# Kernel optimization log

Hardware: AMD Instinct MI355X
Metric: run time of the kernel (lower is better)

The kernel has to match this reference:

```python
import math
import jax
import jax.numpy as jnp
from jax import lax

D_MODEL = 1024
BATCH = 8
SEQ = 2048
DEPTH = 2

GRID_W = 64
CTX_LEN = 256
N_MIXERS = 2
N_MLA_LAYERS = (DEPTH + N_MIXERS - 1) // N_MIXERS
N_S5_LAYERS = DEPTH // N_MIXERS
EPS = 1e-6

MLA_HEADS = 16
QK_NOPE_DIM = 64
QK_ROPE_DIM = 32
V_HEAD_DIM = 64
Q_LORA_RANK = 256
KV_LORA_RANK = 128
MLA_WIDTH = MLA_HEADS * V_HEAD_DIM
QK_DIM = QK_NOPE_DIM + QK_ROPE_DIM
SOFTMAX_SCALE = QK_DIM ** -0.5
ROPE_THETA = 10000.0
Q_BLOCK = 128
MLA_IN_WIDTH = Q_LORA_RANK + KV_LORA_RANK + QK_ROPE_DIM + MLA_WIDTH

S5_WIDTH = D_MODEL
S5_GROUP = 16
S5_GROUPS = S5_WIDTH // S5_GROUP
S5_STATE = 64
DT_MIN = 0.001
DT_MAX = 0.1


def rmsnorm(x, g):
    xf = x.astype(jnp.float32)
    y = xf * lax.rsqrt(jnp.mean(xf * xf, axis=-1, keepdims=True) + EPS)
    return (y * g.astype(jnp.float32)).astype(x.dtype)


def grid_positions(L):
    rows = L // GRID_W
    row = jnp.repeat(jnp.arange(rows, dtype=jnp.int32), GRID_W)
    col = jnp.tile(jnp.arange(GRID_W, dtype=jnp.int32), rows)
    return row, col


def rope_1d(x, pos):
    d = x.shape[-1]
    inv = 1.0 / (ROPE_THETA ** (jnp.arange(0, d, 2, dtype=jnp.float32) / d))
    ang = pos.astype(jnp.float32)[:, None] * inv[None, :]
    cos = jnp.cos(ang)[:, None, :].astype(x.dtype)
    sin = jnp.sin(ang)[:, None, :].astype(x.dtype)
    x1, x2 = x[..., : d // 2], x[..., d // 2:]
    return jnp.concatenate([x1 * cos - x2 * sin, x1 * sin + x2 * cos], axis=-1)


def axial_rope(x, row, col):
    h = x.shape[-1] // 2
    return jnp.concatenate([rope_1d(x[..., :h], row), rope_1d(x[..., h:], col)], axis=-1)


def mla_project(h, w_in, q_norm, w_uq, kv_norm, w_ukv):
    B_, L, _ = h.shape
    p = h @ w_in
    o1 = Q_LORA_RANK
    o2 = o1 + KV_LORA_RANK
    o3 = o2 + QK_ROPE_DIM
    cq, ckv, kr, z = p[..., :o1], p[..., o1:o2], p[..., o2:o3], p[..., o3:]
    q = (rmsnorm(cq, q_norm) @ w_uq).reshape(B_, L, MLA_HEADS, QK_DIM)
    kv = (rmsnorm(ckv, kv_norm) @ w_ukv).reshape(B_, L, MLA_HEADS, QK_NOPE_DIM + V_HEAD_DIM)
    q_nope, q_rope = q[..., :QK_NOPE_DIM], q[..., QK_NOPE_DIM:]
    k_nope, v = kv[..., :QK_NOPE_DIM], kv[..., QK_NOPE_DIM:]
    return q_nope, q_rope, k_nope, kr[:, :, None, :], v, z


def mla_keys(k_nope, kr):
    kr_b = jnp.broadcast_to(kr, k_nope.shape[:-1] + (QK_ROPE_DIM,))
    return jnp.concatenate([k_nope, kr_b], axis=-1)


def attend(q, k, v):
    s = jnp.einsum('bqhd,bkhd->bhqk', q.astype(jnp.float32), k.astype(jnp.float32)) * SOFTMAX_SCALE
    p = jax.nn.softmax(s, axis=-1)
    return jnp.einsum('bhqk,bkhd->bqhd', p, v.astype(jnp.float32)).astype(v.dtype)


def mla_mixer(h_lat, h_ctx, need_ctx, w_in, q_norm, w_uq, kv_norm, w_ukv, w_out):
    B_, L, _ = h_lat.shape
    Lc = h_ctx.shape[1]
    row, col = grid_positions(L)
    qn_l, qr_l, kn_l, kr_l, v_l, z_l = mla_project(h_lat, w_in, q_norm, w_uq, kv_norm, w_ukv)
    qn_c, qr_c, kn_c, kr_c, v_c, z_c = mla_project(h_ctx, w_in, q_norm, w_uq, kv_norm, w_ukv)
    q_lat = jnp.concatenate([qn_l, axial_rope(qr_l, row, col)], axis=-1)
    k_lat = mla_keys(kn_l, axial_rope(kr_l, row, col))
    k_ctx = mla_keys(kn_c, kr_c)
    k_all = jnp.concatenate([k_ctx, k_lat], axis=1)
    v_all = jnp.concatenate([v_c, v_l], axis=1)
    nb = L // Q_BLOCK
    qb = jnp.transpose(q_lat.reshape(B_, nb, Q_BLOCK, MLA_HEADS, QK_DIM), (1, 0, 2, 3, 4))
    ob = lax.map(lambda qq: attend(qq, k_all, v_all), qb)
    o_lat = jnp.transpose(ob, (1, 0, 2, 3, 4)).reshape(B_, L, MLA_WIDTH)
    out_lat = (o_lat * jax.nn.silu(z_l)) @ w_out
    out_ctx = None
    if need_ctx:
        q_ctx = jnp.concatenate([qn_c, qr_c], axis=-1)
        o_ctx = attend(q_ctx, k_ctx, v_c).reshape(B_, Lc, MLA_WIDTH)
        out_ctx = (o_ctx * jax.nn.silu(z_c)) @ w_out
    return out_lat, out_ctx


def s5_discretise(a_re, a_im, log_step, b_re, b_im):
    dt = jnp.exp(log_step.astype(jnp.float32))[:, None]
    ar = a_re.astype(jnp.float32)
    ai = a_im.astype(jnp.float32)
    mag = jnp.exp(ar * dt)
    lb_re = mag * jnp.cos(ai * dt)
    lb_im = mag * jnp.sin(ai * dt)
    den = ar * ar + ai * ai
    nr = lb_re - 1.0
    f_re = ((nr * ar + lb_im * ai) / den)[..., None]
    f_im = ((lb_im * ar - nr * ai) / den)[..., None]
    br = b_re.astype(jnp.float32)
    bi = b_im.astype(jnp.float32)
    bb_re = f_re * br - f_im * bi
    bb_im = f_re * bi + f_im * br
    return lb_re, lb_im, bb_re, bb_im


def linear_recurrence_combine(e1, e2):
    a1r, a1i, b1r, b1i = e1
    a2r, a2i, b2r, b2i = e2
    return (a2r * a1r - a2i * a1i,
            a2r * a1i + a2i * a1r,
            a2r * b1r - a2i * b1i + b2r,
            a2r * b1i + a2i * b1r + b2i)


def s5_scan(u, disc, c_re, c_im, s0, reverse):
    lb_re, lb_im, bb_re, bb_im = disc
    L = u.shape[1]
    bu_re = jnp.einsum('blgc,gpc->blgp', u, bb_re)
    bu_im = jnp.einsum('blgc,gpc->blgp', u, bb_im)
    if s0 is not None:
        s0r, s0i = s0
        idx = L - 1 if reverse else 0
        bu_re = bu_re.at[:, idx].add(lb_re * s0r - lb_im * s0i)
        bu_im = bu_im.at[:, idx].add(lb_re * s0i + lb_im * s0r)
    a_re = jnp.broadcast_to(lb_re, (1, L) + lb_re.shape)
    a_im = jnp.broadcast_to(lb_im, (1, L) + lb_im.shape)
    _, _, s_re, s_im = lax.associative_scan(
        linear_recurrence_combine, (a_re, a_im, bu_re, bu_im), reverse=reverse, axis=1)
    y = (jnp.einsum('blgp,gcp->blgc', s_re, c_re.astype(jnp.float32))
         - jnp.einsum('blgp,gcp->blgc', s_im, c_im.astype(jnp.float32)))
    fin = (s_re[:, 0], s_im[:, 0]) if reverse else (s_re[:, -1], s_im[:, -1])
    return y, fin


def s5_finish(y_ssm, u, z, d, w_glu, b_glu, w_out):
    B_, L, _ = u.shape
    y = y_ssm.reshape(B_, L, S5_WIDTH) + d.astype(jnp.float32) * u.astype(jnp.float32)
    y = jax.nn.gelu(y).astype(u.dtype)
    y = y * jax.nn.sigmoid(y @ w_glu + b_glu)
    return (y * jax.nn.silu(z)) @ w_out


def s5_mixer(h_lat, h_ctx, need_ctx, w_in, a_re, a_im, log_step, b_re, b_im, c_re, c_im,
             d, w_glu, b_glu, w_out):
    B_, L, _ = h_lat.shape
    Lc = h_ctx.shape[1]
    p_l = h_lat @ w_in
    p_c = h_ctx @ w_in
    u_l, z_l = p_l[..., :S5_WIDTH], p_l[..., S5_WIDTH:]
    u_c, z_c = p_c[..., :S5_WIDTH], p_c[..., S5_WIDTH:]
    g_l = u_l.astype(jnp.float32).reshape(B_, L, S5_GROUPS, S5_GROUP)
    g_c = u_c.astype(jnp.float32).reshape(B_, Lc, S5_GROUPS, S5_GROUP)
    y_l = jnp.zeros_like(g_l)
    y_c = jnp.zeros_like(g_c)
    for k, rev in enumerate((False, True)):
        disc = s5_discretise(a_re[k], a_im[k], log_step[k], b_re[k], b_im[k])
        yc_k, s_fin = s5_scan(g_c, disc, c_re[k], c_im[k], None, rev)
        yl_k, _ = s5_scan(g_l, disc, c_re[k], c_im[k], s_fin, rev)
        y_l = y_l + yl_k
        y_c = y_c + yc_k
    out_lat = s5_finish(y_l, u_l, z_l, d, w_glu, b_glu, w_out)
    out_ctx = s5_finish(y_c, u_c, z_c, d, w_glu, b_glu, w_out) if need_ctx else None
    return out_lat, out_ctx


def setup_inputs(seed: int = 0) -> dict:
    key = jax.random.key(seed)
    ks = jax.random.split(key, 32)

    def nrm(k, shape, scale):
        return jax.random.normal(k, shape, jnp.float32) * scale

    D, E = D_MODEL, MLA_WIDTH
    G, P, CH = S5_GROUPS, S5_STATE, S5_GROUP
    a_im_base = jnp.pi * jnp.arange(P, dtype=jnp.float32)
    return {
        'x': nrm(ks[0], (BATCH, SEQ, D), 1.0),
        'c': nrm(ks[1], (BATCH, D), 1.0),
        'ctx': nrm(ks[2], (BATCH, CTX_LEN, D), 1.0),
        'c_ctx': nrm(ks[3], (D,), 1.0),
        'ada_w': nrm(ks[4], (DEPTH, D, 3 * D), 0.5 * D ** -0.5),
        'ada_b': nrm(ks[5], (DEPTH, 3 * D), 0.01),
        'norm_g': 1.0 + nrm(ks[6], (DEPTH, D), 0.01),
        'mla_w_in': nrm(ks[7], (N_MLA_LAYERS, D, MLA_IN_WIDTH), D ** -0.5),
        'mla_q_norm': 1.0 + nrm(ks[8], (N_MLA_LAYERS, Q_LORA_RANK), 0.01),
        'mla_w_uq': nrm(ks[9], (N_MLA_LAYERS, Q_LORA_RANK, MLA_HEADS * QK_DIM), Q_LORA_RANK ** -0.5),
        'mla_kv_norm': 1.0 + nrm(ks[10], (N_MLA_LAYERS, KV_LORA_RANK), 0.01),
        'mla_w_ukv': nrm(ks[11], (N_MLA_LAYERS, KV_LORA_RANK, MLA_HEADS * (QK_NOPE_DIM + V_HEAD_DIM)),
                         KV_LORA_RANK ** -0.5),
        'mla_w_out': nrm(ks[12], (N_MLA_LAYERS, E, D), E ** -0.5),
        's5_w_in': nrm(ks[13], (N_S5_LAYERS, D, 2 * S5_WIDTH), D ** -0.5),
        's5_a_re': -0.5 + nrm(ks[14], (N_S5_LAYERS, 2, G, P), 0.01),
        's5_a_im': a_im_base + nrm(ks[15], (N_S5_LAYERS, 2, G, P), 0.01),
        's5_log_step': jax.random.uniform(ks[16], (N_S5_LAYERS, 2, G), jnp.float32,
                                          math.log(DT_MIN), math.log(DT_MAX)),
        's5_b_re': nrm(ks[17], (N_S5_LAYERS, 2, G, P, CH), (2 * CH) ** -0.5),
        's5_b_im': nrm(ks[18], (N_S5_LAYERS, 2, G, P, CH), (2 * CH) ** -0.5),
        's5_c_re': nrm(ks[19], (N_S5_LAYERS, 2, G, CH, P), P ** -0.5),
        's5_c_im': nrm(ks[20], (N_S5_LAYERS, 2, G, CH, P), P ** -0.5),
        's5_d': nrm(ks[21], (N_S5_LAYERS, S5_WIDTH), 1.0),
        's5_w_glu': nrm(ks[22], (N_S5_LAYERS, S5_WIDTH, S5_WIDTH), S5_WIDTH ** -0.5),
# ... rest of the reference not shown
```

## Files before the change

kernel.hip:

```cpp
#include <hip/hip_runtime.h>
#include <hip/hip_cooperative_groups.h>
#include <cstdio>
namespace cg = cooperative_groups;
#ifndef DUP
#define DUP 0
#endif
#ifndef USE_NAIVE
#define USE_NAIVE 0
#endif
#ifndef SINGLE_LAUNCH
#define SINGLE_LAUNCH 1
#endif

#define DI __device__ __forceinline__
typedef unsigned short bfr;

constexpr int D = 1024, NB = 8, SEQ = 2048, LC = 256, LALL = 2304;
constexpr int TOK = NB * LALL;
constexpr int NLAT = NB * SEQ;
constexpr int NH = 16, DQK = 96, DV = 64;
constexpr int NIN0 = 1440, NIN1 = 2048;
constexpr float EPS = 1e-6f;
constexpr float QSCALE = 0.10206207261596577f * 1.4426950408889634f;
constexpr int TC = 32;
constexpr int NCH = LALL / TC;
constexpr int NCHL = SEQ / TC;

enum { I_X = 0, I_C, I_CTX, I_CCTX, I_ADAW, I_ADAB, I_NORMG, I_WIN0, I_QNORM, I_WUQ, I_KVNORM, I_WUKV, I_WOUT0,
       I_WIN1, I_ARE, I_AIM, I_LOGSTEP, I_BRE, I_BIM, I_CRE, I_CIM, I_S5D, I_WGLU, I_BGLU, I_WOUT1, I_FINALG, N_INPUTS };

constexpr size_t al256(size_t x) { return (x + 255) & ~(size_t)255; }
constexpr size_t O_WT_IN0 = 0;
constexpr size_t O_WT_UQ = O_WT_IN0 + al256((size_t)NIN0 * 1024 * 2);
constexpr size_t O_WT_UKV = O_WT_UQ + al256((size_t)1536 * 256 * 2);
constexpr size_t O_WT_OUT0 = O_WT_UKV + al256((size_t)2048 * 128 * 2);
constexpr size_t O_WT_IN1 = O_WT_OUT0 + al256((size_t)1024 * 1024 * 2);
constexpr size_t O_WT_GLU = O_WT_IN1 + al256((size_t)2048 * 1024 * 2);
constexpr size_t O_WT_OUT1 = O_WT_GLU + al256((size_t)1024 * 1024 * 2);
constexpr size_t O_MOD = O_WT_OUT1 + al256((size_t)1024 * 1024 * 2);
constexpr size_t O_RS0 = O_MOD + al256((size_t)2 * 9 * 3072 * 4);
constexpr size_t O_PART1 = O_RS0 + al256((size_t)TOK * 4);
constexpr size_t O_PART2 = O_PART1 + al256((size_t)16 * TOK * 4);
constexpr size_t O_X1CTX = O_PART2 + al256((size_t)16 * NLAT * 4);
constexpr size_t O_KTAB = O_X1CTX + al256((size_t)NB * LC * 1024 * 4);
constexpr size_t O_WST = O_KTAB + al256((size_t)64 * 63 * 256 * 2);
constexpr size_t O_VOP = O_WST + al256((size_t)64 * 256 * 512 * 2);
constexpr size_t O_BAR = O_VOP + al256((size_t)64 * 512 * 256 * 2);
constexpr size_t BAR_BYTES = 3456 * 4;
constexpr size_t O_LAYER = O_BAR + al256(BAR_BYTES);
constexpr size_t O_PC = O_LAYER;
constexpr size_t O_SZ0 = O_PC + al256((size_t)TOK * 384 * 2);
constexpr size_t O_K = O_SZ0 + al256((size_t)TOK * 1024 * 2);
constexpr size_t O_VT = O_K + al256((size_t)NB * NH * LALL * 64 * 2);
constexpr size_t O_OG = O_VT + al256((size_t)NB * NH * DV * LALL * 2);
constexpr size_t O_KR = O_OG + al256((size_t)TOK * 1024 * 2);
constexpr size_t O_END0 = O_KR + al256((size_t)TOK * 32 * 2);
constexpr size_t O_H0 = O_OG;
constexpr size_t O_U2 = O_LAYER;
constexpr size_t O_SZ1 = O_U2 + al256((size_t)64 * TOK * 16 * 2);
constexpr size_t O_SLOC = O_SZ1 + al256((size_t)NLAT * 1024 * 2);
constexpr int SLOC_ROWS = 640;
constexpr size_t O_SIN = O_SLOC + al256((size_t)64 * SLOC_ROWS * 256 * 4);
constexpr size_t O_YG = O_SIN + al256((size_t)64 * (NB * NCHL) * 256 * 2);
constexpr size_t O_H1 = O_YG + al256((size_t)NLAT * 1024 * 2);
constexpr size_t O_END1 = O_H1 + al256((size_t)TOK * 1024 * 2);
constexpr size_t O_Y2 = O_SLOC;
constexpr size_t WS_NEED = (O_END0 > O_END1 ? O_END0 : O_END1);
static_assert(WS_NEED <= (size_t)256 * 1024 * 1024, "workspace too large");
static_assert((size_t)NB * NH * LALL * DQK * 2 <= (size_t)NLAT * 1024 * 4, "Q does not fit d_out");

struct Params {
  const float* in[N_INPUTS];
  float* out;
  char* ws;
  int prog[32];
  int nprog;
  int pad;
};

DI bfr f2bf(float x) {
  unsigned u = __float_as_uint(x);
  u += 0x7fffu + ((u >> 16) & 1u);
  return (bfr)(u >> 16);
}
typedef __bf16 bf2_t __attribute__((ext_vector_type(2)));
typedef float f2_t __attribute__((ext_vector_type(2)));
DI unsigned pk2(float a, float b) {
  f2_t v = {a, b};
  bf2_t r = __builtin_convertvector(v, bf2_t);
  return __builtin_bit_cast(unsigned, r);
}
DI int opaque_tid() {
  int t = threadIdx.x;
  asm volatile("" : "+v"(t));
  return t;
}
DI float bf2f(bfr b) { return __uint_as_float(((unsigned)b) << 16); }
DI float silu_f(float v) { return v / (1.f + __expf(-v)); }
DI float sigmoid_f(float v) { return 1.f / (1.f + __expf(-v)); }
DI float gelu_tanh(float v) {
  float u = 0.7978845608028654f * (v + 0.044715f * v * v * v);
  return 0.5f * v * (1.f + tanhf(u));
}
DI float wave_sum(float v) {
#pragma unroll
  for (int o = 32; o > 0; o >>= 1) v += __shfl_xor(v, o);
  return v;
}
DI float wave_max(float v) {
#pragma unroll
  for (int o = 32; o > 0; o >>= 1) v = fmaxf(v, __shfl_xor(v, o));
  return v;
}
DI const float* xrow0(const Params& p, int tok) {
  int b = tok / LALL, pos = tok - b * LALL;
  return pos < LC ? p.in[I_CTX] + ((size_t)(b * LC + pos)) * D : p.in[I_X] + ((size_t)(b * SEQ + pos - LC)) * D;
}
DI float* xrow1(const Params& p, int tok) {
  int b = tok / LALL, pos = tok - b * LALL;
  return pos < LC ? (float*)(p.ws + O_X1CTX) + ((size_t)(b * LC + pos)) * D : p.out + ((size_t)(b * SEQ + pos - LC)) * D;
}
DI const float* modrow(const Params& p, int layer, int tok) {
  int b = tok / LALL, pos = tok - b * LALL;
  int r = pos < LC ? 8 : b;
  return (const float*)(p.ws + O_MOD) + ((size_t)(layer * 9 + r)) * 3072;
}
DI void rope_cs(int fi, int posv, float& cs, float& sn) {
  float inv = __builtin_amdgcn_exp2f(-(float)fi * (13.287712379549449f / 8.f));
  float rev = (float)posv * inv * 0.15915494309189535f;
  rev -= floorf(rev);
  sn = __builtin_amdgcn_sinf(rev);
  cs = __builtin_amdgcn_cosf(rev);
}
DI float rope_apply(int j, float v, float vp, int lpos) {
  int posv = (j & 16) ? (lpos & 63) : (lpos >> 6);
  float cs, sn;
  rope_cs(j & 7, posv, cs, sn);
  return (j & 8) ? (vp * sn + v * cs) : (v * cs - vp * sn);
}

DI void s5_disc(const Params& p, int dir, int g, int pp, double& dt, double& ar, double& ai, float& fr, float& fi) {
  dt = exp((double)p.in[I_LOGSTEP][dir * 64 + g]);
  ar = (double)p.in[I_ARE][(dir * 64 + g) * 64 + pp];
  ai = (double)p.in[I_AIM][(dir * 64 + g) * 64 + pp];
  double mag = exp(ar * dt);
  double a = ai * dt;
  a -= 6.283185307179586 * rint(a * 0.15915494309189535);
// ... 23 lines not shown
DI void prep_transpose(const Params& p, int widx, int tile, char* smem) {
  const int tidx_ = opaque_tid();
  int K, N;
  size_t dst;
  const float* W;
  const float* scl = nullptr;
  switch (widx) {
    case 0: W = p.in[I_WIN0]; K = 1024; N = NIN0; dst = O_WT_IN0; break;
    case 1: W = p.in[I_WUQ]; K = 256; N = 1536; dst = O_WT_UQ; scl = p.in[I_QNORM]; break;
    case 2: W = p.in[I_WUKV]; K = 128; N = 2048; dst = O_WT_UKV; scl = p.in[I_KVNORM]; break;
    case 3: W = p.in[I_WOUT0]; K = 1024; N = 1024; dst = O_WT_OUT0; break;
    case 4: W = p.in[I_WIN1]; K = 1024; N = NIN1; dst = O_WT_IN1; break;
    case 5: W = p.in[I_WGLU]; K = 1024; N = 1024; dst = O_WT_GLU; break;
    default: W = p.in[I_WOUT1]; K = 1024; N = 1024; dst = O_WT_OUT1; break;
  }
  float (*t)[33] = (float (*)[33])smem;
  int ntn = N / 32;
  int kt = tile / ntn, nt = tile - kt * ntn;
  int tx = tidx_ & 31, ty = tidx_ >> 5;
  float v[16];
#pragma unroll
  for (int i = 0; i < 16; ++i) {
    int k = kt * 128 + ty + 8 * i, n = nt * 32 + tx;
    v[i] = W[(size_t)k * N + n];
  }
  if (scl) {
#pragma unroll
    for (int i = 0; i < 16; ++i) v[i] *= scl[kt * 128 + ty + 8 * i];
  }
#pragma unroll
  for (int i = 0; i < 16; ++i) t[ty + 8 * i][tx] = v[i];
  __syncthreads();
  bfr* Wt = (bfr*)(p.ws + dst);
  {
    int nl = tidx_ >> 3, kc = (tidx_ & 7) * 16;
    unsigned w[8];
#pragma unroll
    for (int j = 0; j < 8; ++j) w[j] = pk2(t[kc + 2 * j][nl], t[kc + 2 * j + 1][nl]);
    uint4* dstp = (uint4*)(Wt + (size_t)(nt * 32 + nl) * K + kt * 128 + kc);
    dstp[0] = make_uint4(w[0], w[1], w[2], w[3]);
    dstp[1] = make_uint4(w[4], w[5], w[6], w[7]);
  }
  __syncthreads();
}

DI void prep_mod(const Params& p, int unit, char* smem) {
  const int tidx_ = opaque_tid();
  int layer = unit / 192, cgp = unit - layer * 192;
  float* sil = (float*)smem;
  float* red = sil + 9 * 1024;
  for (int i = tidx_; i < 9 * 1024; i += 256) {
    int r = i >> 10, k = i & 1023;
    float v = r < 8 ? p.in[I_C][r * 1024 + k] : p.in[I_CCTX][k];
    sil[i] = silu_f(v);
  }
  __syncthreads();
  int nn = tidx_ & 15, kg = tidx_ >> 4;
  int n = cgp * 16 + nn;
  const float* W = p.in[I_ADAW] + (size_t)layer * 1024 * 3072 + n;
  float acc[9];
#pragma unroll
  for (int r = 0; r < 9; ++r) acc[r] = 0.f;
#pragma unroll 1
  for (int k0 = kg * 64; k0 < kg * 64 + 64; k0 += 32) {
    float wv[32];
#pragma unroll
    for (int j = 0; j < 32; ++j) wv[j] = W[(size_t)(k0 + j) * 3072];
#pragma unroll
    for (int j = 0; j < 32; ++j) {
#pragma unroll
      for (int r = 0; r < 9; ++r) acc[r] += sil[r * 1024 + k0 + j] * wv[j];
    }
  }
#pragma unroll
  for (int r = 0; r < 9; ++r) red[(kg * 9 + r) * 16 + nn] = acc[r];
  __syncthreads();
  if (tidx_ < 144) {
    int r = tidx_ >> 4, c = tidx_ & 15;
    int nc = cgp * 16 + c;
    float s = p.in[I_ADAB][layer * 3072 + nc];
#pragma unroll
    for (int g = 0; g < 16; ++g) s += red[(g * 9 + r) * 16 + c];
    ((float*)(p.ws + O_MOD))[((size_t)(layer * 9 + r)) * 3072 + nc] = s;
  }
  __syncthreads();
}

DI void prep_ktab(const Params& p, int unit, char* smem) {
  const int tidx_ = opaque_tid();
  int g = unit / 7, lg = unit - g * 7;
  float2* E = (float2*)smem;
  int tid = tidx_;
  const bool use_f = lg >= 3, use_r = lg <= 3;
  for (int i = tid; i < 9 * 128; i += 256) {
    int l = i >> 7, dir = (i >> 6) & 1, pp = i & 63;
    int lag = lg * 9 + l - 31;
    bool used = (dir == 0) ? (lag >= 0) : (lag <= 0);
    float2 e = make_float2(0.f, 0.f);
    if (used) {
      double dt, ar, ai;
      float fr, fi, wr, wi;
      s5_disc(p, dir, g, pp, dt, ar, ai, fr, fi);
      s5_pow(dt, ar, ai, lag < 0 ? -lag : lag, wr, wi);
      e.x = wr * fr - wi * fi;
      e.y = wr * fi + wi * fr;
    }
    E[(l * 2 + dir) * 64 + pp] = e;
  }
  float* PB = (float*)(E + 9 * 128);
  for (int dir = 0; dir < 2; ++dir) {
    if (dir == 0 ? !use_f : !use_r) continue;
    const float4* s0 = (const float4*)(p.in[I_BRE] + ((size_t)(dir * 64 + g)) * 1024);
    const float4* s1 = (const float4*)(p.in[I_BIM] + ((size_t)(dir * 64 + g)) * 1024);
    const float4* s2 = (const float4*)(p.in[I_CRE] + ((size_t)(dir * 64 + g)) * 1024);
    const float4* s3 = (const float4*)(p.in[I_CIM] + ((size_t)(dir * 64 + g)) * 1024);
    float4* d = (float4*)(PB + dir * 4096);
    d[tid] = s0[tid];
    d[256 + tid] = s1[tid];
    d[512 + tid] = s2[tid];
    d[768 + tid] = s3[tid];
  }
  __syncthreads();
  int c = tid >> 4, c2 = tid & 15;
  float acc[9];
#pragma unroll
  for (int l = 0; l < 9; ++l) acc[l] = 0.f;
  for (int dir = 0; dir < 2; ++dir) {
    if (dir == 0 ? !use_f : !use_r) continue;
    const float* bre = PB + dir * 4096;
    const float* bim = bre + 1024;
    const float* cre = bre + 2048;
    const float* cim = bre + 3072;
#pragma unroll 4
    for (int pp = 0; pp < 64; ++pp) {
      float br = bre[pp * 16 + c2], bi = bim[pp * 16 + c2];
      float cr = cre[c * 64 + pp], ci = cim[c * 64 + pp];
      float mr = cr * br - ci * bi, mi = cr * bi + ci * br;
#pragma unroll
      for (int l = 0; l < 9; ++l) {
        float2 e = E[(l * 2 + dir) * 64 + pp];
        acc[l] += mr * e.x - mi * e.y;
      }
    }
  }
  bfr* KT = (bfr*)(p.ws + O_KTAB);
#pragma unroll
  for (int l = 0; l < 9; ++l) KT[(((size_t)g * 63 + lg * 9 + l) * 16 + c) * 16 + c2] = f2bf(acc[l]);
  __syncthreads();
}

DI void prep_ops(const Params& p, int unit) {
  const int tidx_ = opaque_tid();
  int idx = unit * 256 + tidx_;
  int pp = idx & 63, t = (idx >> 6) & 31, dir = (idx >> 11) & 1, g = idx >> 12;
  double dt, ar, ai;
  float fr, fi, wr, wi;
  s5_disc(p, dir, g, pp, dt, ar, ai, fr, fi);
  s5_pow(dt, ar, ai, dir == 0 ? (TC - 1 - t) : t, wr, wi);
  float er = wr * fr - wi * fi, ei = wr * fi + wi * fr;
  const float* bre = p.in[I_BRE] + (((size_t)(dir * 64 + g)) * 64 + pp) * 16;
  const float* bim = p.in[I_BIM] + (((size_t)(dir * 64 + g)) * 64 + pp) * 16;
  bfr* wst = (bfr*)(p.ws + O_WST) + (size_t)g * 256 * 512;
  bfr* rre = wst + (size_t)(dir * 128 + pp) * 512 + t * 16;
  bfr* rim = wst + (size_t)(dir * 128 + 64 + pp) * 512 + t * 16;
#pragma unroll
  for (int c2 = 0; c2 < 16; ++c2) {
    float br = bre[c2], bi = bim[c2];
    rre[c2] = f2bf(er * br - ei * bi);
    rim[c2] = f2bf(er * bi + ei * br);
  }
  s5_pow(dt, ar, ai, dir == 0 ? (t + 1) : (TC - t), wr, wi);
  const float* cre = p.in[I_CRE] + ((size_t)(dir * 64 + g)) * 16 * 64;
  const float* cim = p.in[I_CIM] + ((size_t)(dir * 64 + g)) * 16 * 64;
  bfr* vop = (bfr*)(p.ws + O_VOP) + (size_t)g * 512 * 256;
#pragma unroll
  for (int c = 0; c < 16; ++c) {
    float cr = cre[c * 64 + pp], ci = cim[c * 64 + pp];
    float dr = cr * wr - ci * wi, di = cr * wi + ci * wr;
    vop[(size_t)(t * 16 + c) * 256 + dir * 128 + pp] = f2bf(dr);
    vop[(size_t)(t * 16 + c) * 256 + dir * 128 + 64 + pp] = f2bf(-di);
  }
}

constexpr int TR_T0 = 8 * 45, TR_T1 = 2 * 48, TR_T2 = 1 * 64, TR_T3 = 256, TR_T4 = 8 * 64, TR_T5 = 256, TR_T6 = 256;
constexpr int TR_TOTAL = TR_T0 + TR_T1 + TR_T2 + TR_T3 + TR_T4 + TR_T5 + TR_T6;
constexpr int U_MOD = 384, U_RS0 = 0, U_KTAB = 64 * 7, U_OPS = 64 * 2 * 64 * 32 / 256;
constexpr int PREP_A_UNITS = U_MOD + TR_T0 + TR_T1 + TR_T2 + TR_T3;
constexpr int PREP_B_UNITS = TR_T4 + TR_T5 + TR_T6 + U_KTAB + U_OPS;

DI void phase_prep(const Params& p, char* smem) {
  for (int u = blockIdx.x; u < PREP_A_UNITS; u += gridDim.x) {
    int v = u;
    if (v < U_MOD) { prep_mod(p, v, smem); continue; }
    v -= U_MOD;
    int w = 0;
    if (v >= TR_T0) { v -= TR_T0; w = 1;
      if (v >= TR_T1) { v -= TR_T1; w = 2;
        if (v >= TR_T2) { v -= TR_T2; w = 3; } } }
    prep_transpose(p, w, v, smem);
  }
}
DI void phase_prep_b(const Params& p, char* smem, int first_blk) {
  if (first_blk >= (int)gridDim.x) first_blk = 0;
  if ((int)blockIdx.x < first_blk) return;
  const int nb = gridDim.x - first_blk;
  for (int u = blockIdx.x - first_blk; u < PREP_B_UNITS; u += nb) {
    int v = u;
    if (v < TR_T4 + TR_T5 + TR_T6) {
      int w = 4;
      if (v >= TR_T4) { v -= TR_T4; w = 5;
        if (v >= TR_T5) { v -= TR_T5; w = 6; } }
      prep_transpose(p, w, v, smem);
      continue;
    }
    v -= TR_T4 + TR_T5 + TR_T6;
    if (v < U_KTAB) { prep_ktab(p, v, smem); continue; }
    v -= U_KTAB;
    prep_ops(p, v);
  }
}

DI float rs_from_part(const float* part, int nrows, int r) {
  float s = 0.f;
#pragma unroll
  for (int j = 0; j < 16; ++j) s += part[(size_t)j * nrows + r];
  return rsqrtf(s * (1.f / 1024.f) + EPS);
}

DI void phase_final(const Params& p) {
  const int tidx_ = opaque_tid();
  const float* part = (const float*)(p.ws + O_PART2);
  const float4* g4 = (const float4*)p.in[I_FINALG];
  int lane = tidx_ & 63;
  float4 g[4];
#pragma unroll
  for (int i = 0; i < 4; ++i) g[i] = g4[lane + 64 * i];
  for (int r = (blockIdx.x * 4 + (tidx_ >> 6)) * 2; r < NLAT; r += gridDim.x * 8) {
    float4* row0 = (float4*)(p.out + (size_t)r * D);
    float4* row1 = row0 + D / 4;
    float4 v0[4], v1[4];
#pragma unroll
    for (int i = 0; i < 4; ++i) {
      v0[i] = row0[lane + 64 * i];
      v1[i] = row1[lane + 64 * i];
    }
    float ps = part[(size_t)(lane & 15) * NLAT + r + ((lane >> 4) & 1)];
    ps += __shfl_xor(ps, 1);
    ps += __shfl_xor(ps, 2);
    ps += __shfl_xor(ps, 4);
    ps += __shfl_xor(ps, 8);
    const float rs0 = rsqrtf(__shfl(ps, 0) * (1.f / 1024.f) + EPS);
    const float rs1 = rsqrtf(__shfl(ps, 16) * (1.f / 1024.f) + EPS);
#pragma unroll
    for (int i = 0; i < 4; ++i) {
      float4 a = v0[i], c = v1[i];
      a.x *= rs0 * g[i].x; a.y *= rs0 * g[i].y; a.z *= rs0 * g[i].z; a.w *= rs0 * g[i].w;
      c.x *= rs1 * g[i].x; c.y *= rs1 * g[i].y; c.z *= rs1 * g[i].z; c.w *= rs1 * g[i].w;
      row0[lane + 64 * i] = a;
      row1[lane + 64 * i] = c;
    }
  }
}

typedef short bf16x8 __attribute__((ext_vector_type(8)));
typedef short s16x4 __attribute__((ext_vector_type(4)));
typedef float f32x16 __attribute__((ext_vector_type(16)));
#define SCHED_FENCE() __builtin_amdgcn_sched_barrier(0)
#define MFMA32(a, b, c) __builtin_amdgcn_mfma_f32_32x32x16_bf16((a), (b), (c), 0, 0, 0)
DI int xcd_swz(int u, int per) {
  int x = u & 7, q = u >> 3;
  int qq = q / per;
  return (x + 8 * qq) * per + (q - qq * per);
}
DI int crow(int i, int h) { return (i & 3) + 8 * (i >> 2) + 4 * h; }

constexpr int LDT = 40;
struct GemmSmem {
  bfr A[2][128 * LDT];
  bfr B[2][128 * LDT];
  float rs[128];
};
static_assert(sizeof(GemmSmem) <= SMEM_BYTES, "smem");

DI void zero_acc(f32x16 (&acc)[2][2]) {
#pragma unroll
  for (int a = 0; a < 2; ++a)
#pragma unroll
    for (int b = 0; b < 2; ++b)
#pragma unroll
      for (int i = 0; i < 16; ++i) acc[a][b][i] = 0.f;
}

#define GSTAGE_DECL uint4 ga0, ga1, gb0, gb1, gc0, gc1, gd0, gd1
#define GSTAGE_ARGS ga0, ga1, gb0, gb1, gc0, gc1, gd0, gd1
#define GSTAGE_PARAMS uint4 &a0, uint4 &a1, uint4 &b0, uint4 &b1, uint4 &c0, uint4 &c1, uint4 &d0, uint4 &d1
template <class AAddr, class BAddr>
DI void gemm_prefetch(GSTAGE_PARAMS, AAddr aaddr, BAddr baddr) {
  const int tid = opaque_tid();
  const int lrow = tid >> 2, lkc = (tid & 3) * 8;
  b0 = *(const uint4*)baddr(lrow, lkc);
  b1 = *(const uint4*)baddr(lrow + 64, lkc);
// ... 526 lines not shown
  {
    const int dvc = (lane & 7) * 8;
    uint4 ov[4], zv[4];
#pragma unroll
    for (int c = 0; c < 4; ++c) {
      int ql = c * 8 + (lane >> 3);
      size_t tok = (size_t)b * LALL + qpos0 + wave * 32 + ql;
      ov[c] = *(const uint4*)(wl + ql * 72 + dvc);
      zv[c] = *(const uint4*)((const bfr*)(p.ws + O_SZ0) + tok * 1024 + hh * 64 + dvc);
    }
#pragma unroll
    for (int c = 0; c < 4; ++c) {
      int ql = c * 8 + (lane >> 3);
      size_t tok = (size_t)b * LALL + qpos0 + wave * 32 + ql;
      float4 o0 = bf4_to_f4(make_uint2(ov[c].x, ov[c].y)), o1 = bf4_to_f4(make_uint2(ov[c].z, ov[c].w));
      float4 z0 = bf4_to_f4(make_uint2(zv[c].x, zv[c].y)), z1 = bf4_to_f4(make_uint2(zv[c].z, zv[c].w));
      uint4 out;
      out.x = pk2(o0.x * z0.x, o0.y * z0.y);
      out.y = pk2(o0.z * z0.z, o0.w * z0.w);
      out.z = pk2(o1.x * z1.x, o1.y * z1.y);
      out.w = pk2(o1.z * z1.z, o1.w * z1.w);
      *(uint4*)((bfr*)(p.ws + O_OG) + tok * 1024 + hh * 64 + dvc) = out;
    }
  }
  __syncthreads();
}

DI void phase_o3(const Params& p, char* smem) {
  AttnSmem* sm = (AttnSmem*)smem;
  const int xcd = blockIdx.x & 7, local = blockIdx.x >> 3, nloc = gridDim.x >> 3;
  for (int j = local; j < 256; j += nloc) {
    int u = xcd * 256 + j;
    attn_item(p, sm, u >> 4, LC + (u & 15) * 128, LALL);
  }
  for (int j = local; j < 32; j += nloc) {
    int u = xcd * 32 + j;
    attn_item(p, sm, u >> 1, (u & 1) * 128, LC);
  }
}

template <int LAYER>
DI void phase_oproj(const Params& p, char* smem) {
  GemmSmem* sm = (GemmSmem*)smem;
  WAVE_IDS
  constexpr int NROWS = LAYER == 0 ? TOK : NLAT;
  const int NT = 8, units = (NROWS / 128) * NT;
  const bfr* Ab = (const bfr*)(p.ws + (LAYER == 0 ? O_OG : O_Y2));
  const bfr* WT = (const bfr*)(p.ws + (LAYER == 0 ? O_WT_OUT0 : O_WT_OUT1));
  float* part = (float*)(p.ws + (LAYER == 0 ? O_PART1 : O_PART2));
  auto Aof = [&](int m0) { return [=](int row, int k) { return Ab + (size_t)(m0 + row) * 1024 + k; }; };
  auto Bof = [&](int n0) { return [=](int row, int k) { return WT + (size_t)(n0 + row) * 1024 + k; }; };
  GSTAGE_DECL;
  if ((int)blockIdx.x < units) {
    const int us = xcd_swz(blockIdx.x, NT);
    gemm_prefetch(GSTAGE_ARGS, Aof((us / NT) * 128), Bof((us % NT) * 128));
  }
  for (int u = blockIdx.x; u < units; u += gridDim.x) {
    const int us = xcd_swz(u, NT);
    int mt = us / NT, nt = us - mt * NT;
    int m0 = mt * 128, n0 = nt * 128;
    f32x16 acc[2][2];
    zero_acc(acc);
    gemm_main(acc, 32, Aof(m0), Bof(n0), sm, GSTAGE_ARGS);
    if (u + (int)gridDim.x < units) {
      const int us1 = xcd_swz(u + gridDim.x, NT);
      gemm_prefetch(GSTAGE_ARGS, Aof((us1 / NT) * 128), Bof((us1 % NT) * 128));
    }
    const float* xin;
    float* xout;
    const float* gt;
    if (LAYER == 0) {
      xin = xrow0(p, m0);
      xout = xrow1(p, m0);
      gt = modrow(p, 0, m0) + 2048;
    } else {
      xin = p.out + (size_t)m0 * 1024;
      xout = p.out + (size_t)m0 * 1024;
      gt = (const float*)(p.ws + O_MOD) + ((size_t)(9 + (m0 >> 11))) * 3072 + 2048;
    }
    {
      float* wl = (float*)sm + wave * 2048;
      const int ccol = n0 + wn * 64 + (lane & 15) * 4;
      const float4 g4 = *(const float4*)(gt + ccol);
#pragma unroll
      for (int mi = 0; mi < 2; ++mi) {
        float4 v[8], xv[8];
#pragma unroll
        for (int c = 0; c < 8; ++c)
          xv[c] = *(const float4*)(xin + (size_t)(wm * 64 + mi * 32 + c * 4 + (lane >> 4)) * 1024 + ccol);
        stage_half(acc, mi, wl, v, lane);
#pragma unroll
        for (int c = 0; c < 8; ++c) {
          int row = wm * 64 + mi * 32 + c * 4 + (lane >> 4);
          float4 o;
          o.x = xv[c].x + g4.x * v[c].x;
          o.y = xv[c].y + g4.y * v[c].y;
          o.z = xv[c].z + g4.z * v[c].z;
          o.w = xv[c].w + g4.w * v[c].w;
          *(float4*)(xout + (size_t)row * 1024 + ccol) = o;
          if (LAYER == 1) {
            float sq = o.x * o.x + o.y * o.y + o.z * o.z + o.w * o.w;
            sq += __shfl_xor(sq, 1);
            sq += __shfl_xor(sq, 2);
            sq += __shfl_xor(sq, 4);
            sq += __shfl_xor(sq, 8);
            if ((lane & 15) == 0) part[(size_t)(nt * 2 + wn) * NROWS + m0 + row] = sq;
          }
        }
      }
      __syncthreads();
    }
  }
  if (LAYER == 0) {
    __syncthreads();
    phase_prep_b(p, smem, units % (int)gridDim.x);
  }
}

DI void phase_o5(const Params& p, char* smem) {
  GemmSmem* sm = (GemmSmem*)smem;
  WAVE_IDS
  const int ULAT = (NLAT / 128) * 16, units = ULAT + (NB * LC / 128) * 8;
  const bfr* WT = (const bfr*)(p.ws + O_WT_IN1);
  bfr* U2 = (bfr*)(p.ws + O_U2);
  bfr* SZ1 = (bfr*)(p.ws + O_SZ1);
  const bfr* Ah = (const bfr*)(p.ws + O_H1);
  auto coords = [&](int u, int& m0, int& n0) {
    if (u < ULAT) {
      const int us = xcd_swz(u, 16);
      int mtl = us >> 4;
      m0 = (mtl >> 4) * LALL + LC + (mtl & 15) * 128;
      n0 = (us & 15) * 128;
    } else {
      const int us = xcd_swz(u - ULAT, 8);
      int mtc = us >> 3;
      m0 = (mtc >> 1) * LALL + (mtc & 1) * 128;
      n0 = (us & 7) * 128;
    }
  };
  auto Aof = [&](int m0) { return [=](int row, int k) { return Ah + (size_t)(m0 + row) * 1024 + k; }; };
  auto Bof = [&](int n0) { return [=](int row, int k) { return WT + (size_t)(n0 + row) * 1024 + k; }; };
  GSTAGE_DECL;
  if ((int)blockIdx.x < units) {
    int m1, n1;
    coords(blockIdx.x, m1, n1);
    gemm_prefetch(GSTAGE_ARGS, Aof(m1), Bof(n1));
  }
  for (int u = blockIdx.x; u < units; u += gridDim.x) {
    int m0, n0;
    coords(u, m0, n0);
    int b = m0 / LALL, pos0 = m0 - b * LALL;
    f32x16 acc[2][2];
    zero_acc(acc);
    gemm_main(acc, 32, Aof(m0), Bof(n0), sm, GSTAGE_ARGS);
    if (u + (int)gridDim.x < units) {
      int m1, n1;
      coords(u + gridDim.x, m1, n1);
      gemm_prefetch(GSTAGE_ARGS, Aof(m1), Bof(n1));
    }
    {
      float* wl = (float*)sm + wave * 2048;
      const int col = n0 + wn * 64 + (lane & 7) * 8;
      const bool isu = col < 1024;
#pragma unroll
      for (int mi = 0; mi < 2; ++mi) {
        float4 lo[4], hi[4];
        stage_half8(acc, mi, wl, lo, hi, lane);
#pragma unroll
        for (int c = 0; c < 4; ++c) {
          int row = wm * 64 + mi * 32 + c * 8 + (lane >> 3);
          int tok = m0 + row;
          uint4 o;
          bfr* dst;
          if (isu) {
            o.x = pk2(lo[c].x, lo[c].y);
            o.y = pk2(lo[c].z, lo[c].w);
            o.z = pk2(hi[c].x, hi[c].y);
            o.w = pk2(hi[c].z, hi[c].w);
            dst = U2 + ((size_t)(col >> 4) * TOK + tok) * 16 + (col & 15);
          } else {
            o.x = pk2(silu_f(lo[c].x), silu_f(lo[c].y));
            o.y = pk2(silu_f(lo[c].z), silu_f(lo[c].w));
            o.z = pk2(silu_f(hi[c].x), silu_f(hi[c].y));
            o.w = pk2(silu_f(hi[c].z), silu_f(hi[c].w));
            dst = SZ1 + ((size_t)(b * SEQ + pos0 + row - LC)) * 1024 + (col - 1024);
          }
          *(uint4*)dst = o;
        }
      }
      __syncthreads();
    }
  }
}

DI void phase_o6(const Params& p, char* smem) {
  GemmSmem* sm = (GemmSmem*)smem;
  WAVE_IDS
  const int NROW = NB * NCH;
  const int units = 64 * 5 * 2;
  const bfr* U2 = (const bfr*)(p.ws + O_U2);
  const bfr* WST = (const bfr*)(p.ws + O_WST);
  float* SLOC = (float*)(p.ws + O_SLOC);
  for (int u = blockIdx.x; u < units; u += gridDim.x) {
    const int us = xcd_swz(u, 10);
    int g = us / 10, rem = us - g * 10;
    int mt = rem >> 1, nt = rem & 1;
    int m0 = mt * 128, n0 = nt * 128;
    const bfr* Ag = U2 + (size_t)g * TOK * 16;
    const bfr* Bg = WST + (size_t)g * 256 * 512;
    f32x16 acc[2][2];
    zero_acc(acc);
    gemm_full(
        acc, 16,
        [&](int row, int k) {
          int rr = m0 + row;
          rr = rr < NROW ? rr : NROW - 1;
          return Ag + (size_t)rr * 512 + k;
        },
        [&](int row, int k) { return Bg + (size_t)(n0 + row) * 512 + k; }, sm);
#pragma unroll
    for (int mi = 0; mi < 2; ++mi)
#pragma unroll
      for (int ni = 0; ni < 2; ++ni) {
        int col = n0 + wn * 64 + ni * 32 + r;
#pragma unroll
        for (int i = 0; i < 16; ++i) {
          int row = m0 + wm * 64 + mi * 32 + crow(i, h);
          SLOC[((size_t)g * SLOC_ROWS + row) * 256 + col] = acc[mi][ni][i];
        }
      }
  }
}

DI void phase_o7(const Params& p) {
  const int tidx_ = opaque_tid();
  const float* SLOC = (const float*)(p.ws + O_SLOC);
  bfr* SIN = (bfr*)(p.ws + O_SIN);
  const int total = NB * 64 * 2 * 64;
  for (int idx = blockIdx.x * 256 + tidx_; idx < total; idx += gridDim.x * 256) {
    int pp = idx & 63, dir = (idx >> 6) & 1, g = (idx >> 7) & 63, b = idx >> 13;
    double dt, ar, ai;
    float fr, fi, lr, li;
    s5_disc(p, dir, g, pp, dt, ar, ai, fr, fi);
    s5_pow(dt, ar, ai, TC, lr, li);
    float sr = 0.f, si = 0.f;
    auto cpos = [&](int step) { return dir == 0 ? step : (step < 8 ? 7 - step : NCH - 1 - (step - 8)); };
    const float* slb = SLOC + ((size_t)g * SLOC_ROWS + b * NCH) * 256 + dir * 128 + pp;
    bfr* sob = SIN + ((size_t)g * (NB * NCHL) + b * NCHL) * 256 + dir * 128 + pp;
#pragma unroll 1
    for (int s0 = 0; s0 < NCH; s0 += 24) {
      float lre[24], lim[24];
#pragma unroll
      for (int j = 0; j < 24; ++j) {
        const float* sl = slb + (size_t)cpos(s0 + j) * 256;
// ... 247 lines not shown
#if !defined(ONLY) || ONLY == 5
    case PH_O4: phase_oproj<0>(p, smem); break;
#endif
#if !defined(ONLY) || ONLY == 6
    case PH_O5: phase_o5(p, smem); break;
#endif
#if !defined(ONLY) || ONLY == 7
    case PH_O6: phase_o6(p, smem); break;
#endif
#if !defined(ONLY) || ONLY == 8
    case PH_O7: phase_o7(p); break;
#endif
#if !defined(ONLY) || ONLY == 9
    case PH_O8: phase_o8(p, smem); break;
#endif
#if !defined(ONLY) || ONLY == 10
    case PH_O9: phase_o9(p, smem); break;
#endif
#if !defined(ONLY) || ONLY == 11
    case PH_O10: phase_oproj<1>(p, smem); break;
#endif
    case PH_H0: phase_hconv<0>(p); break;
    case PH_H1: phase_hconv<1>(p); break;
    default: break;
  }
}

__global__ void __launch_bounds__(256, 2) mega_one(Params p, int ph) {
  __shared__ __attribute__((aligned(16))) char smem[SMEM_BYTES];
  run_phase(p, ph, smem);
}

#if !defined(ONLY) && SINGLE_LAUNCH
__global__ void __launch_bounds__(256, 2) mega(Params p) {
  __shared__ __attribute__((aligned(16))) char smem[SMEM_BYTES];
  __shared__ uint4 xb_words;
  if (threadIdx.x == 0) xb_words = make_uint4(0u, 0u, 0u, 0u);
  __syncthreads();
  if (p.nprog < 0) cg::this_grid().sync();
  const XcdBarrier xb = xcd_barrier_post((unsigned*)(p.ws + O_BAR), (volatile LAS unsigned*)&xb_words);
  cg::grid_group grid = cg::this_grid();
#if !defined(OMIT) || OMIT != 0
  phase_prep(p, smem);
#endif
  xcd_barrier(xb);
#if (DUP >> 0) & 1
  phase_prep(p, smem);
  xcd_barrier(xb);
#endif
  phase_hconv<0>(p);
  xcd_barrier(xb);
#if !defined(OMIT) || OMIT != 1
  phase_o1(p, smem);
#endif
  xcd_barrier(xb);
#if (DUP >> 1) & 1
  phase_o1(p, smem);
  xcd_barrier(xb);
#endif
#if !defined(OMIT) || OMIT != 2
  phase_o2(p, smem);
#endif
  xcd_barrier(xb);
#if (DUP >> 2) & 1
  phase_o2(p, smem);
  xcd_barrier(xb);
#endif
#if !defined(OMIT) || OMIT != 3
  phase_o3(p, smem);
#endif
  xcd_barrier(xb);
#if (DUP >> 3) & 1
  phase_o3(p, smem);
  xcd_barrier(xb);
#endif
#if !defined(OMIT) || OMIT != 4
  phase_oproj<0>(p, smem);
#endif
  xcd_barrier(xb);
#if (DUP >> 4) & 1
  phase_oproj<0>(p, smem);
  xcd_barrier(xb);
#endif
  phase_hconv<1>(p);
  xcd_barrier(xb);
#if !defined(OMIT) || OMIT != 5
  phase_o5(p, smem);
#endif
  xcd_barrier(xb);
#if (DUP >> 5) & 1
  phase_o5(p, smem);
  xcd_barrier(xb);
#endif
#if !defined(OMIT) || OMIT != 6
  phase_o6(p, smem);
#endif
  xcd_barrier(xb);
#if (DUP >> 6) & 1
  phase_o6(p, smem);
  xcd_barrier(xb);
#endif
#if !defined(OMIT) || OMIT != 7
  phase_o7(p);
#endif
  xcd_barrier(xb);
#if (DUP >> 7) & 1
  phase_o7(p);
  xcd_barrier(xb);
#endif
#if !defined(OMIT) || OMIT != 8
  phase_o8(p, smem);
#endif
  xcd_barrier(xb);
#if (DUP >> 8) & 1
  phase_o8(p, smem);
  xcd_barrier(xb);
#endif
#if !defined(OMIT) || OMIT != 9
  phase_o9(p, smem);
#endif
  xcd_barrier(xb);
#if (DUP >> 9) & 1
  phase_o9(p, smem);
  xcd_barrier(xb);
#endif
#if !defined(OMIT) || OMIT != 10
  phase_oproj<1>(p, smem);
#endif
  xcd_barrier(xb);
#if !defined(OMIT) || OMIT != 11
  phase_final(p);
#endif
}
#else
__global__ void mega(Params p) {}
#endif


extern "C" void kernel_launch(void* const* d_in, const int* in_sizes, int n_in, void* d_out, int out_size, void* d_ws,
                              size_t ws_size, hipStream_t stream) {
  static int grid_blocks = 0;
  if (!grid_blocks) {
    int dev = 0, cus = 0, per_cu = 0;
    hipGetDevice(&dev);
    hipDeviceGetAttribute(&cus, hipDeviceAttributeMultiprocessorCount, dev);
#if SINGLE_LAUNCH
    hipOccupancyMaxActiveBlocksPerMultiprocessor(&per_cu, mega, 256, 0);
#else
    hipOccupancyMaxActiveBlocksPerMultiprocessor(&per_cu, mega_one, 256, 0);
#endif
    if (per_cu < 1) per_cu = 1;
    if (per_cu > 2) per_cu = 2;
    grid_blocks = cus * per_cu;
  }
  if (ws_size < WS_NEED || n_in < N_INPUTS) {
    fprintf(stderr, "workspace too small or bad inputs: %zu < %zu\n", ws_size, (size_t)WS_NEED);
    return;
  }
  Params p{};
  for (int i = 0; i < N_INPUTS; ++i) p.in[i] = (const float*)d_in[i];
  p.out = (float*)d_out;
  p.ws = (char*)d_ws;
#ifndef PROG
#define PROG PH_PREP, PH_H0, PH_O1, PH_O2, PH_O3, PH_O4, PH_H1, PH_O5, PH_O6, PH_O7, PH_O8, PH_O9, PH_O10, PH_FINAL
#endif
  const int prog[] = {PROG};
  p.nprog = (int)(sizeof(prog) / sizeof(int));
  for (int i = 0; i < p.nprog; ++i) p.prog[i] = prog[i];
#if SINGLE_LAUNCH
  hipMemsetAsync((char*)d_ws + O_BAR, 0, BAR_BYTES, stream);
  void* args[] = {&p};
  hipError_t e = hipLaunchCooperativeKernel((void*)mega, dim3(grid_blocks), dim3(256), args, 0, stream);
  if (e != hipSuccess) fprintf(stderr, "cooperative launch failed: %s (grid %d)\n", hipGetErrorString(e), grid_blocks);
#else
  for (int i = 0; i < p.nprog; ++i) {
    mega_one<<<dim3(grid_blocks), dim3(256), 0, stream>>>(p, p.prog[i]);
  }
#endif
}
```

Baseline: 1.036 ms.

## Fold layer-1 RMSNorm/modulation into o-proj epilogue and S5 input GEMM

Removes the separate hconv phase that normalized and modulated the residual stream before the S5 input projection, along with its grid barrier. The layer-0 output projection epilogue now writes x times (norm_g*(1+scale)) as bf16 and always accumulates squared-sum partials. The S5 input GEMM epilogue applies the per-row rsqrt scale and adds a precomputed shift@W_in bias, computed in a new prep unit. This saves a full pass over the token activations and one barrier, at the cost of extra epilogue work and a rank-1 algebraic rewrite that shifts rounding slightly.

Result: no change. 1.019 ms (-1.6%).

```diff
diff --git a/kernel.hip b/kernel.hip
--- a/kernel.hip
+++ b/kernel.hip
@@ -47,7 +47,8 @@
 constexpr size_t O_VOP = O_WST + al256((size_t)64 * 256 * 512 * 2);
 constexpr size_t O_BAR = O_VOP + al256((size_t)64 * 512 * 256 * 2);
 constexpr size_t BAR_BYTES = 3456 * 4;
-constexpr size_t O_LAYER = O_BAR + al256(BAR_BYTES);
+constexpr size_t O_SHW = O_BAR + al256(BAR_BYTES);
+constexpr size_t O_LAYER = O_SHW + al256((size_t)9 * 2048 * 4);
 constexpr size_t O_PC = O_LAYER;
 constexpr size_t O_SZ0 = O_PC + al256((size_t)TOK * 384 * 2);
 constexpr size_t O_K = O_SZ0 + al256((size_t)TOK * 1024 * 2);
@@ -62,7 +63,8 @@
 constexpr int SLOC_ROWS = 640;
 constexpr size_t O_SIN = O_SLOC + al256((size_t)64 * SLOC_ROWS * 256 * 4);
 constexpr size_t O_YG = O_SIN + al256((size_t)64 * (NB * NCHL) * 256 * 2);
-constexpr size_t O_H1 = O_YG + al256((size_t)NLAT * 1024 * 2);
+constexpr size_t O_YG_END = O_YG + al256((size_t)NLAT * 1024 * 2);
+constexpr size_t O_H1 = (O_END0 > O_YG_END ? O_END0 : O_YG_END);
 constexpr size_t O_END1 = O_H1 + al256((size_t)TOK * 1024 * 2);
 constexpr size_t O_Y2 = O_SLOC;
 constexpr size_t WS_NEED = (O_END0 > O_END1 ? O_END0 : O_END1);
@@ -252,6 +254,47 @@
 #pragma unroll
     for (int g = 0; g < 16; ++g) s += red[(g * 9 + r) * 16 + c];
     ((float*)(p.ws + O_MOD))[((size_t)(layer * 9 + r)) * 3072 + nc] = s;
+  }
+  __syncthreads();
+}
+
+DI void prep_shw(const Params& p, int unit, char* smem) {
+  const int tidx_ = opaque_tid();
+  int cgp = unit;
+  float* sil = (float*)smem;
+  float* red = sil + 9 * 1024;
+  for (int i = tidx_; i < 9 * 1024; i += 256) {
+    int r = i >> 10, k = i & 1023;
+    sil[i] = ((const float*)(p.ws + O_MOD))[((size_t)(9 + r)) * 3072 + k];
+  }
+  __syncthreads();
+  int nn = tidx_ & 15, kg = tidx_ >> 4;
+  int n = cgp * 16 + nn;
+  const float* W = p.in[I_WIN1] + n;
+  float acc[9];
+#pragma unroll
+  for (int r = 0; r < 9; ++r) acc[r] = 0.f;
+#pragma unroll 1
+  for (int k0 = kg * 64; k0 < kg * 64 + 64; k0 += 32) {
+    float wv[32];
+#pragma unroll
+    for (int j = 0; j < 32; ++j) wv[j] = W[(size_t)(k0 + j) * 2048];
+#pragma unroll
+    for (int j = 0; j < 32; ++j) {
+#pragma unroll
+      for (int r = 0; r < 9; ++r) acc[r] += sil[r * 1024 + k0 + j] * wv[j];
+    }
+  }
+#pragma unroll
+  for (int r = 0; r < 9; ++r) red[(kg * 9 + r) * 16 + nn] = acc[r];
+  __syncthreads();
+  if (tidx_ < 144) {
+    int r = tidx_ >> 4, c = tidx_ & 15;
+    int nc = cgp * 16 + c;
+    float s = 0.f;
+#pragma unroll
+    for (int g = 0; g < 16; ++g) s += red[(g * 9 + r) * 16 + c];
+    ((float*)(p.ws + O_SHW))[(size_t)r * 2048 + nc] = s;
   }
   __syncthreads();
 }
@@ -356,7 +399,8 @@
 constexpr int TR_TOTAL = TR_T0 + TR_T1 + TR_T2 + TR_T3 + TR_T4 + TR_T5 + TR_T6;
 constexpr int U_MOD = 384, U_RS0 = 0, U_KTAB = 64 * 7, U_OPS = 64 * 2 * 64 * 32 / 256;
 constexpr int PREP_A_UNITS = U_MOD + TR_T0 + TR_T1 + TR_T2 + TR_T3;
-constexpr int PREP_B_UNITS = TR_T4 + TR_T5 + TR_T6 + U_KTAB + U_OPS;
+constexpr int U_SHW = 128;
+constexpr int PREP_B_UNITS = TR_T4 + TR_T5 + TR_T6 + U_KTAB + U_OPS + U_SHW;
 
 DI void phase_prep(const Params& p, char* smem) {
   for (int u = blockIdx.x; u < PREP_A_UNITS; u += gridDim.x) {
@@ -386,7 +430,9 @@
     v -= TR_T4 + TR_T5 + TR_T6;
     if (v < U_KTAB) { prep_ktab(p, v, smem); continue; }
     v -= U_KTAB;
-    prep_ops(p, v);
+    if (v < U_OPS) { prep_ops(p, v); continue; }
+    v -= U_OPS;
+    prep_shw(p, v, smem);
   }
 }
 
@@ -1079,6 +1125,13 @@
       float* wl = (float*)sm + wave * 2048;
       const int ccol = n0 + wn * 64 + (lane & 15) * 4;
       const float4 g4 = *(const float4*)(gt + ccol);
+      float4 gm1 = make_float4(0.f, 0.f, 0.f, 0.f);
+      bfr* XG = (bfr*)(p.ws + O_H1);
+      if (LAYER == 0) {
+        const float4 ngv = *(const float4*)(p.in[I_NORMG] + 1024 + ccol);
+        const float4 scv = *(const float4*)(modrow(p, 1, m0) + 1024 + ccol);
+        gm1 = make_float4(ngv.x * (1.f + scv.x), ngv.y * (1.f + scv.y), ngv.z * (1.f + scv.z), ngv.w * (1.f + scv.w));
+      }
 #pragma unroll
       for (int mi = 0; mi < 2; ++mi) {
         float4 v[8], xv[8];
@@ -1095,7 +1148,10 @@
           o.z = xv[c].z + g4.z * v[c].z;
           o.w = xv[c].w + g4.w * v[c].w;
           *(float4*)(xout + (size_t)row * 1024 + ccol) = o;
-          if (LAYER == 1) {
+          if (LAYER == 0)
+            *(uint2*)(XG + (size_t)(m0 + row) * 1024 + ccol) =
+                make_uint2(pk2(o.x * gm1.x, o.y * gm1.y), pk2(o.z * gm1.z, o.w * gm1.w));
+          {
             float sq = o.x * o.x + o.y * o.y + o.z * o.z + o.w * o.w;
             sq += __shfl_xor(sq, 1);
             sq += __shfl_xor(sq, 2);
@@ -1147,6 +1203,7 @@
     int m0, n0;
     coords(u, m0, n0);
     int b = m0 / LALL, pos0 = m0 - b * LALL;
+    if (tid < 128) sm->rs[tid] = rs_from_part((const float*)(p.ws + O_PART1), TOK, m0 + tid);
     f32x16 acc[2][2];
     zero_acc(acc);
     gemm_main(acc, 32, Aof(m0), Bof(n0), sm, GSTAGE_ARGS);
@@ -1159,6 +1216,8 @@
       float* wl = (float*)sm + wave * 2048;
       const int col = n0 + wn * 64 + (lane & 7) * 8;
       const bool isu = col < 1024;
+      const float* shw = (const float*)(p.ws + O_SHW) + (size_t)(pos0 < LC ? 8 : b) * 2048 + col;
+      const float4 bs0 = *(const float4*)shw, bs1 = *(const float4*)(shw + 4);
 #pragma unroll
       for (int mi = 0; mi < 2; ++mi) {
         float4 lo[4], hi[4];
@@ -1167,6 +1226,11 @@
         for (int c = 0; c < 4; ++c) {
           int row = wm * 64 + mi * 32 + c * 8 + (lane >> 3);
           int tok = m0 + row;
+          {
+            const float rsc = sm->rs[row];
+            lo[c].x = lo[c].x * rsc + bs0.x; lo[c].y = lo[c].y * rsc + bs0.y; lo[c].z = lo[c].z * rsc + bs0.z; lo[c].w = lo[c].w * rsc + bs0.w;
+            hi[c].x = hi[c].x * rsc + bs1.x; hi[c].y = hi[c].y * rsc + bs1.y; hi[c].z = hi[c].z * rsc + bs1.z; hi[c].w = hi[c].w * rsc + bs1.w;
+          }
           uint4 o;
           bfr* dst;
           if (isu) {
@@ -1580,8 +1644,6 @@
   phase_oproj<0>(p, smem);
   xcd_barrier(xb);
 #endif
-  phase_hconv<1>(p);
-  xcd_barrier(xb);
 #if !defined(OMIT) || OMIT != 5
   phase_o5(p, smem);
 #endif
@@ -1660,7 +1722,7 @@
   p.out = (float*)d_out;
   p.ws = (char*)d_ws;
 #ifndef PROG
-#define PROG PH_PREP, PH_H0, PH_O1, PH_O2, PH_O3, PH_O4, PH_H1, PH_O5, PH_O6, PH_O7, PH_O8, PH_O9, PH_O10, PH_FINAL
+#define PROG PH_PREP, PH_H0, PH_O1, PH_O2, PH_O3, PH_O4, PH_O5, PH_O6, PH_O7, PH_O8, PH_O9, PH_O10, PH_FINAL
 #endif
   const int prog[] = {PROG};
   p.nprog = (int)(sizeof(prog) / sizeof(int));
```
